# Optimization experiments

Hardware: AMD Instinct MI355X
Metric: run time of the kernel (lower is better)

## Reference

```python
"""Hybrid chunk-causal streaming-encoder block (Hymba-style parallel head groups).

One layer (DEPTH=1) over x: (BATCH, SEQ, D_MODEL) float32 -> (BATCH, SEQ, D_MODEL).
16 learned meta tokens are prepended (positions 0..15, their own leading chunk),
then per layer:
  h += 1/2 * SwiGLU_1(RMSNorm(h))                        (macaron half-step FFN)
  u  = RMSNorm(h); P = u @ W_in                           (one combined projection)
  head group A (512 cols of mixing width): differential attention, QK-norm, ALiBi,
      block-causal chunk mask, 128-query blocks
  head group B (512 cols): RWKV-7 time mixing (token shift, data-dependent decay,
      generalised delta-rule vector state, bonus term, gate)
  h += concat(A, B) @ W_out                               (one output projection)
  h += 1/2 * SwiGLU_2(RMSNorm(h))
Meta positions are dropped from the output.
"""
import math
import jax, jax.numpy as jnp
from jax import lax

D_MODEL = 1024
BATCH = 8
SEQ = 2048
DEPTH = 1

CHUNK = 64
N_META = 16
Q_BLOCK = 128
D_MIX = D_MODEL
ATTN_WIDTH = D_MIX // 2
RWKV_WIDTH = D_MIX - ATTN_WIDTH
DA_HEAD_DIM = 64
DA_HEADS = ATTN_WIDTH // (2 * DA_HEAD_DIM)
RW_HEAD_DIM = 64
RW_HEADS = RWKV_WIDTH // RW_HEAD_DIM
W_LORA = 64
A_LORA = 64
G_LORA = 128
ATTN_COLS = 3 * ATTN_WIDTH
RW_COLS = 3 * RWKV_WIDTH + W_LORA + A_LORA + G_LORA
IN_COLS = ATTN_COLS + RW_COLS
D_FF = ((8 * D_MODEL // 3 + 255) // 256) * 256
RMS_EPS = 1e-6
GN_EPS = 64e-5


def rms_norm(x, g):
    xf = x.astype(jnp.float32)
    y = xf * lax.rsqrt(jnp.mean(xf * xf, axis=-1, keepdims=True) + RMS_EPS)
    return (y * g.astype(jnp.float32)).astype(x.dtype)


def swiglu(x, w_gate, w_up, w_down):
    return (jax.nn.silu(x @ w_gate) * (x @ w_up)) @ w_down


def token_shift(x):
    return jnp.pad(x, ((0, 0), (1, 0), (0, 0)))[:, :-1]


def chunk_index(pos):
    return (pos - N_META) // CHUNK


def alibi_slopes(n_heads):
    return 2.0 ** (-8.0 * (jnp.arange(n_heads, dtype=jnp.float32) + 1.0) / n_heads)


def _diff_attn_block(q, qpos, k, v, kpos, slopes, lam):
    scale = DA_HEAD_DIM ** -0.5
    s = jnp.einsum('bqhcd,bkhcd->bhcqk', q, k).astype(jnp.float32) * scale
    dist = jnp.abs(qpos[:, None] - kpos[None, :]).astype(jnp.float32)
    s = s - slopes[None, :, None, None, None] * dist[None, None, None]
    visible = chunk_index(kpos)[None, :] <= chunk_index(qpos)[:, None]
    s = jnp.where(visible[None, None, None], s, -jnp.inf)
    p = jax.nn.softmax(s, axis=-1)
    attn = p[:, :, 0] - lam * p[:, :, 1]
    return jnp.einsum('bhqk,bkhe->bqhe', attn.astype(v.dtype), v)


def diff_attention_mixer(p, pos, slopes, q_gain, k_gain, lambda_vecs, out_gain, lam_init):
    B, L, _ = p.shape
    q, k, v = jnp.split(p, 3, axis=-1)
    q = rms_norm(q.reshape(B, L, DA_HEADS, 2, DA_HEAD_DIM), q_gain)
    k = rms_norm(k.reshape(B, L, DA_HEADS, 2, DA_HEAD_DIM), k_gain)
    v = v.reshape(B, L, DA_HEADS, 2 * DA_HEAD_DIM)
    lv = lambda_vecs.astype(jnp.float32)
    lam = jnp.exp(jnp.sum(lv[0] * lv[1])) - jnp.exp(jnp.sum(lv[2] * lv[3])) + lam_init

    def attend(qb, qpos):
        return _diff_attn_block(qb, qpos, k, v, pos, slopes, lam)

    y_meta = attend(q[:, :N_META], pos[:N_META])
    nb = (L - N_META) // Q_BLOCK
    qb = jnp.swapaxes(q[:, N_META:].reshape(B, nb, Q_BLOCK, DA_HEADS, 2, DA_HEAD_DIM), 0, 1)
    pb = pos[N_META:].reshape(nb, Q_BLOCK)
    y = lax.map(lambda args: attend(args[0], args[1]), (qb, pb))
    y = jnp.swapaxes(y, 0, 1).reshape(B, L - N_META, DA_HEADS, 2 * DA_HEAD_DIM)
    y = jnp.concatenate([y_meta, y], axis=1)
    y = rms_norm(y, out_gain) * (1.0 - lam_init)
    return y.reshape(B, L, ATTN_WIDTH)


def _heads(t):
    return t.reshape(t.shape[:-1] + (RW_HEADS, RW_HEAD_DIM))


def _rwkv7_scan(r, w, k, v, a, b):
    B, L, H, N = r.shape

    def step(S, inp):
        r_t, w_t, k_t, v_t, a_t, b_t = inp
        sa = jnp.einsum('bhij,bhj->bhi', S, a_t)
        S = (S * w_t[:, :, None, :] + sa[..., None] * b_t[:, :, None, :]
             + v_t[..., None] * k_t[:, :, None, :])
        return S, jnp.einsum('bhij,bhj->bhi', S, r_t)

    xs = tuple(jnp.swapaxes(t, 0, 1) for t in (r, w, k, v, a, b))
    _, y = lax.scan(step, jnp.zeros((B, H, N, N), jnp.float32), xs)
    return jnp.swapaxes(y, 0, 1)


def rwkv7_mixer(p, mu, w0, w_up, a0, a_up, g_up, k_k, k_a, r_k, ln_w, ln_b):
    B, L, _ = p.shape
    p = p + (token_shift(p) - p) * mu
    splits = [RWKV_WIDTH, 2 * RWKV_WIDTH, 3 * RWKV_WIDTH,
              3 * RWKV_WIDTH + W_LORA, 3 * RWKV_WIDTH + W_LORA + A_LORA]
    r, k, v, xw, xa, xg = jnp.split(p, splits, axis=-1)
    w_log = -jax.nn.softplus(-(w0 + jnp.tanh(xw) @ w_up).astype(jnp.float32)) - 0.5
    decay = jnp.exp(-jnp.exp(w_log))
    a = _heads(jax.nn.sigmoid((a0 + xa @ a_up).astype(jnp.float32)))
    g = jax.nn.sigmoid(xg) @ g_up
    kk = _heads((k * k_k).astype(jnp.float32))
    kk = kk / jnp.maximum(jnp.sqrt(jnp.sum(kk * kk, axis=-1, keepdims=True)), 1e-12)
    k_h = _heads(k.astype(jnp.float32)) * (1.0 + (a - 1.0) * _heads(k_a.astype(jnp.float32)))
    r_h = _heads(r.astype(jnp.float32))
    v_h = _heads(v.astype(jnp.float32))
    y = _rwkv7_scan(r_h, _heads(decay), k_h, v_h, -kk, kk * a)
    mean = jnp.mean(y, axis=-1, keepdims=True)
    var = jnp.mean(jnp.square(y - mean), axis=-1, keepdims=True)
    y = (y - mean) * lax.rsqrt(var + GN_EPS) * _heads(ln_w.astype(jnp.float32)) \
        + _heads(ln_b.astype(jnp.float32))
    y = y + jnp.sum(r_h * k_h * r_k.astype(jnp.float32), axis=-1, keepdims=True) * v_h
    return (y.reshape(B, L, RWKV_WIDTH) * g).astype(p.dtype)


def setup_inputs(seed: int = 0) -> dict:
    key = jax.random.key(seed)
    ks = jax.random.split(key, 28)
    f32 = jnp.float32

    def nrm(k, shape, scale):
        return jax.random.normal(k, shape, f32) * scale

    def gain(k, shape):
        return 1.0 + 0.02 * jax.random.normal(k, shape, f32)

    return {
        "x": nrm(ks[0], (BATCH, SEQ, D_MODEL), 1.0),
        "meta_tokens": nrm(ks[1], (N_META, D_MODEL), 1.0),
        "ffn1_norm": gain(ks[2], (DEPTH, D_MODEL)),
        "ffn1_gate": nrm(ks[3], (DEPTH, D_MODEL, D_FF), D_MODEL ** -0.5),
        "ffn1_up": nrm(ks[4], (DEPTH, D_MODEL, D_FF), D_MODEL ** -0.5),
        "ffn1_down": nrm(ks[5], (DEPTH, D_FF, D_MODEL), D_FF ** -0.5),
        "mix_norm": gain(ks[6], (DEPTH, D_MODEL)),
        "w_in": nrm(ks[7], (DEPTH, D_MODEL, IN_COLS), D_MODEL ** -0.5),
        "q_norm": gain(ks[8], (DEPTH, DA_HEAD_DIM)),
        "k_norm": gain(ks[9], (DEPTH, DA_HEAD_DIM)),
        "lambda_vecs": nrm(ks[10], (DEPTH, 4, DA_HEAD_DIM), 0.1),
        "attn_out_norm": gain(ks[11], (DEPTH, 2 * DA_HEAD_DIM)),
        "rw_mu": jax.random.uniform(ks[12], (DEPTH, RW_COLS), f32),
        "rw_w0": jax.random.uniform(ks[13], (DEPTH, RWKV_WIDTH), f32, minval=-5.0, maxval=-1.0),
        "rw_w_up": nrm(ks[14], (DEPTH, W_LORA, RWKV_WIDTH), 0.1),
        "rw_a0": nrm(ks[15], (DEPTH, RWKV_WIDTH), 0.1),
        "rw_a_up": nrm(ks[16], (DEPTH, A_LORA, RWKV_WIDTH), A_LORA ** -0.5),
        "rw_g_up": nrm(ks[17], (DEPTH, G_LORA, RWKV_WIDTH), G_LORA ** -0.5),
        "rw_k_k": 0.85 + nrm(ks[18], (DEPTH, RWKV_WIDTH), 0.05),
        "rw_k_a": 1.0 + nrm(ks[19], (DEPTH, RWKV_WIDTH), 0.05),
        "rw_r_k": nrm(ks[20], (DEPTH, RW_HEADS, RW_HEAD_DIM), 0.1),
        "rw_ln_w": gain(ks[21], (DEPTH, RWKV_WIDTH)),
        "rw_ln_b": nrm(ks[22], (DEPTH, RWKV_WIDTH), 0.02),
        "w_out": nrm(ks[23], (DEPTH, D_MIX, D_MODEL), D_MIX ** -0.5),
        "ffn2_norm": gain(ks[24], (DEPTH, D_MODEL)),
        "ffn2_gate": nrm(ks[25], (DEPTH, D_MODEL, D_FF), D_MODEL ** -0.5),
        "ffn2_up": nrm(ks[26], (DEPTH, D_MODEL, D_FF), D_MODEL ** -0.5),
        "ffn2_down": nrm(ks[27], (DEPTH, D_FF, D_MODEL), D_FF ** -0.5),
    }


def reference(x, meta_tokens, ffn1_norm, ffn1_gate, ffn1_up, ffn1_down, mix_norm, w_in,
              q_norm, k_norm, lambda_vecs, attn_out_norm, rw_mu, rw_w0, rw_w_up, rw_a0,
              rw_a_up, rw_g_up, rw_k_k, rw_k_a, rw_r_k, rw_ln_w, rw_ln_b, w_out,
              ffn2_norm, ffn2_gate, ffn2_up, ffn2_down):
    B = x.shape[0]
    meta = jnp.broadcast_to(meta_tokens[None].astype(x.dtype), (B, N_META, D_MODEL))
    h = jnp.concatenate([meta, x], axis=1)
    L = h.shape[1]
    pos = jnp.arange(L, dtype=jnp.int32)
    slopes = alibi_slopes(DA_HEADS)
    for l in range(DEPTH):
        lam_init = 0.8 - 0.6 * math.exp(-0.3 * l)
        h = h + 0.5 * swiglu(rms_norm(h, ffn1_norm[l]), ffn1_gate[l], ffn1_up[l], ffn1_down[l])
        u = rms_norm(h, mix_norm[l])
        proj = u @ w_in[l]
        y_attn = diff_attention_mixer(proj[..., :ATTN_COLS], pos, slopes, q_norm[l], k_norm[l],
                                      lambda_vecs[l], attn_out_norm[l], lam_init)
        y_rwkv = rwkv7_mixer(proj[..., ATTN_COLS:], rw_mu[l], rw_w0[l], rw_w_up[l], rw_a0[l],
                             rw_a_up[l], rw_g_up[l], rw_k_k[l], rw_k_a[l], rw_r_k[l],
                             rw_ln_w[l], rw_ln_b[l])
        h = h + jnp.concatenate([y_attn, y_rwkv], axis=-1) @ w_out[l]
        h = h + 0.5 * swiglu(rms_norm(h, ffn2_norm[l]), ffn2_gate[l], ffn2_up[l], ffn2_down[l])
    return h[:, N_META:]
```

## Files before the change

kernel.hip:

```cpp
#include <hip/hip_runtime.h>
#include <hip/hip_cooperative_groups.h>
#include <cstdio>
#include <cstdint>
namespace cg = cooperative_groups;
namespace pg8 {
#define PG8_LAS __attribute__((address_space(3)))
typedef unsigned short bf16_t;
typedef short bf16x8 __attribute__((ext_vector_type(8)));
typedef float f32x4 __attribute__((ext_vector_type(4)));
typedef unsigned u32x4 __attribute__((ext_vector_type(4)));
constexpr int BM = 256, BK = 64, HALF = 128, HTB = HALF * BK * 2  , STAGE_BYTES = 8 * HTB, NXCD = 8, WGM = 8;

__host__ __device__ __forceinline__ int lds_byte(int r, int c) { const int st = (r >> 4) * 2 + (c >> 5), rr = r & 15, cc = c & 31, ob = rr * 64 + cc * 2; return st * 1024 + (ob ^ (((ob >> 9) & 1) << 5)); }
__host__ __device__ __forceinline__ void stage_rc(int b, int& R, int& C) { const int st = b / 1024, sb = b % 1024, swz = sb ^ (((sb >> 9) & 1) << 5); R = (st >> 1) * 16 + swz / 64; C = (st & 1) * 32 + (swz % 64) / 2; }
__host__ __device__ __forceinline__ int perm32(int rho) { const int n = rho >> 4, i = rho & 15; return 8 * (i >> 2) + 4 * n + (i & 3); }

struct Unit { int pm, pn; };
struct Gemm { const bf16_t* A; const bf16_t* Bt; int M, N, K; };

struct StaticOrder {
    int nM, nN, nwg, G, c;
    __host__ __device__ void init(int M, int N, int G_, int c_) { nM = M / BM; nN = N / BM; nwg = nM * nN; G = G_; c = c_; }
    __host__ __device__ bool next(int i, Unit& u) const {
        const long L = (long)i * G + c; if (L >= nwg) return false;
// ... 324 lines not shown
#define XB_XGEN(j)  (2304 + 64 * (j))
#define XB_TOP      3328
#define XB_TOPGEN   3392
#define XCD_BAR_WORDS 3456
#define XB_SPIN_CAP (1u << 18)

__device__ __forceinline__ unsigned xb_ld(unsigned* p)              { return __hip_atomic_load(p, __ATOMIC_RELAXED, __HIP_MEMORY_SCOPE_AGENT); }
__device__ __forceinline__ unsigned xb_add(unsigned* p, unsigned v) { return __hip_atomic_fetch_add(p, v, __ATOMIC_RELAXED, __HIP_MEMORY_SCOPE_AGENT); }
__device__ __forceinline__ unsigned xb_xcc_id() { return (unsigned)__builtin_amdgcn_s_getreg((3 << 11) | 20) & 0xFu; }
#define XB_SPIN(cond, bar) do { unsigned _sp = 0; while (cond) { __builtin_amdgcn_s_sleep(1); \
    if ((++_sp & 255u) == 0u) { if (xb_ld(&(bar)[XB_TMO])) break; if (_sp > XB_SPIN_CAP) { atomicAdd(&(bar)[XB_TMO], 1u); break; } } } } while (0)

struct XcdBarrier {
    unsigned* bar; unsigned x;
    volatile LAS unsigned* st;
};

__device__ __forceinline__ XcdBarrier xcd_barrier_post(unsigned* bar, volatile LAS unsigned* st) {
    XcdBarrier b; b.bar = bar; b.x = xb_xcc_id(); b.st = st;
    if (threadIdx.x == 0) (void)xb_add(&bar[XB_XCNT(b.x)], 1u);
    return b;
}
__device__ __forceinline__ void xcd_barrier_complete(unsigned* bar, unsigned x, unsigned& nloc, unsigned& nx) {
    const unsigned G = gridDim.x * gridDim.y * gridDim.z;
    unsigned sum, cnt, mine, sp = 0u;
    for (;;) {
        sum = 0u; cnt = 0u; mine = 0u;
#pragma unroll
        for (unsigned j = 0; j < 16; ++j) { const unsigned c = xb_ld(&bar[XB_XCNT(j)]); sum += c; cnt += (c > 0u) ? 1u : 0u; mine = (j == x) ? c : mine; }
        if (sum == G) break;
        __builtin_amdgcn_s_sleep(1);
        if ((++sp & 255u) == 0u) { if (xb_ld(&bar[XB_TMO])) break; if (sp > XB_SPIN_CAP) { atomicAdd(&bar[XB_TMO], 1u); break; } }
    }
    nloc = mine > 0u ? mine : 1u; nx = cnt > 0u ? cnt : 1u;
}

__device__ __forceinline__ void xcd_barrier(const XcdBarrier& b) {
    asm volatile("s_waitcnt vmcnt(0)" ::: "memory");
    __syncthreads();
    if (threadIdx.x == 0) {
        unsigned* bar = b.bar;
        __builtin_amdgcn_s_waitcnt(0);
        unsigned nloc = b.st[0], nx = b.st[1];
        if (nloc == 0u) { xcd_barrier_complete(bar, b.x, nloc, nx); b.st[0] = nloc; b.st[1] = nx; }
        const unsigned old = xb_add(&bar[XB_XSUB(b.x)], 1u);
        const unsigned gen = old / nloc;
        if (old + 1u == (gen + 1u) * nloc) {
            __builtin_amdgcn_fence(__ATOMIC_RELEASE, "agent");
            asm volatile("s_waitcnt vmcnt(0)" ::: "memory");
            const unsigned og = xb_add(&bar[XB_TOP], 1u);
            const unsigned tg = og / nx;
            if (og + 1u == (tg + 1u) * nx) xb_add(&bar[XB_TOPGEN], 1u);
            else XB_SPIN(xb_ld(&bar[XB_TOPGEN]) == tg, bar);
            __builtin_amdgcn_fence(__ATOMIC_ACQUIRE, "agent");
            xb_add(&bar[XB_XGEN(b.x)], 1u);
            asm volatile("s_waitcnt vmcnt(0)" ::: "memory");
        } else {
            XB_SPIN(xb_ld(&bar[XB_XGEN(b.x)]) == gen, bar);
            __builtin_amdgcn_fence(__ATOMIC_ACQUIRE, "agent");
            asm volatile("s_waitcnt vmcnt(0)" ::: "memory");
        }
    }
    __syncthreads();
}

__device__ __forceinline__ f32x4 meta_tile(const bf16* __restrict__ A, int lda, const bf16* __restrict__ Brow, int K, int lane) {
    const int fr = lane & 15, fq = lane >> 4; const bf16* ap = A + (size_t)fr * lda + 8 * fq; const bf16* bp = Brow + (size_t)fr * K + 8 * fq;
    f32x4 acc = (f32x4){0.f, 0.f, 0.f, 0.f};
#pragma unroll 8
    for (int k = 0; k < K; k += 32) acc = __builtin_amdgcn_mfma_f32_16x16x32_bf16(*(const bf16x8*)(bp + k), *(const bf16x8*)(ap + k), acc, 0, 0, 0);
    return acc;
}
__device__ __forceinline__ int meta_task(int t_per_block_wave, int wid, int G) { return (G - 1 - (int)blockIdx.x) * NWAVES + wid; }
__device__ __forceinline__ void meta_gu1(const Params& P, int wid, int G, int lane) {
    const int fr = lane & 15, fq = lane >> 4; unsigned char* ws = P.ws;
    const bf16* A = (const bf16*)(ws + OFF_RA) + (size_t)MMAIN * DM; const bf16* W = (const bf16*)(ws + OFF_WGU1); bf16* ACT = (bf16*)(ws + OFF_ACT);
    for (int t = meta_task(0, wid, G); t < DFF / 16; t += G * NWAVES) {
        const int n0 = 16 * t; const bf16* gr = W + (size_t)(256 * (n0 / 128) + (n0 % 128)) * DM;
        const f32x4 g = meta_tile(A, DM, gr, DM, lane), u = meta_tile(A, DM, gr + (size_t)128 * DM, DM, lane);
        u32x2 w; w.x = pk2(pg8::silu_f(g[0]) * u[0], pg8::silu_f(g[1]) * u[1]); w.y = pk2(pg8::silu_f(g[2]) * u[2], pg8::silu_f(g[3]) * u[3]);
        *(u32x2*)(ACT + (size_t)(MMAIN + fr) * DFF + n0 + 4 * fq) = w;
    }
}
__device__ __forceinline__ void meta_d1(const Params& P, int wid, int G, int lane) {
    const int fr = lane & 15, fq = lane >> 4; unsigned char* ws = P.ws;
    const bf16* A = (const bf16*)(ws + OFF_ACT) + (size_t)MMAIN * DFF; const bf16* W = (const bf16*)(ws + OFF_WD1); bf16* HB = (bf16*)(ws + OFF_RA); float* ss1 = (float*)(ws + OFF_SS1);
    for (int t = wid * G + (int)blockIdx.x; t < DM / 16; t += G * NWAVES) {
        const int n0 = 16 * t; const f32x4 a = meta_tile(A, DFF, W + (size_t)n0 * DFF, DFF, lane);
        const f32x4 o = *(const f32x4*)(P.in[I_META] + (size_t)fr * DM + n0 + 4 * fq) + a * 0.5f;
        u32x2 w; w.x = pk2(o[0], o[1]); w.y = pk2(o[2], o[3]); *(u32x2*)(HB + (size_t)(MMAIN + fr) * DM + n0 + 4 * fq) = w;
        float ss = (o[0] * o[0] + o[1] * o[1]) + (o[2] * o[2] + o[3] * o[3]); ss += __shfl_xor(ss, 16); ss += __shfl_xor(ss, 32);
        if (fq == 0) atomicAdd(ss1 + MMAIN + fr, ss);
    }
}
__device__ __forceinline__ void meta_win(const Params& P, int wid, int G, int lane) {
    const int fr = lane & 15, fq = lane >> 4; unsigned char* ws = P.ws;
    const bf16* A = (const bf16*)(ws + OFF_RA) + (size_t)MMAIN * DM; const bf16* W = (const bf16*)(ws + OFF_WIN); bf16* PB = (bf16*)(ws + OFF_RB); const float* ss1 = (const float*)(ws + OFF_SS1);
    for (int t = meta_task(0, wid, G); t < INC / 16; t += G * NWAVES) {
        const int n0 = 16 * t; f32x4 a = meta_tile(A, DM, W + (size_t)n0 * DM, DM, lane);
        a = a * __builtin_amdgcn_rsqf(ss1[MMAIN + fr] * (1.0f / 1024.0f) + 1e-6f);
        const int pt = n0 >= 3072 ? 6 : (n0 >> 9), ld = pt == 6 ? 256 : 512, colt = n0 - (pt == 6 ? 3072 : (pt << 9));
        u32x2 w; w.x = pk2(a[0], a[1]); w.y = pk2(a[2], a[3]); *(u32x2*)(PB + (size_t)pt * PIECE_E + (size_t)(MMAIN + fr) * ld + colt + 4 * fq) = w;
    }
}

constexpr float QSCALE = 0.125f * 1.44269504f;
__device__ __forceinline__ u32x4 qk_norm_vals(u32x4 raw, const float* __restrict__ gain, float scale, int lane) {
    float x[8];
#pragma unroll
    for (int i = 0; i < 4; ++i) { x[2 * i] = bf2f(raw[i] & 0xffffu); x[2 * i + 1] = bf2f(raw[i] >> 16); }
    float ss = 0.f;
#pragma unroll
    for (int i = 0; i < 8; ++i) ss += x[i] * x[i];
    ss += __shfl_xor(ss, 1); ss += __shfl_xor(ss, 2); ss += __shfl_xor(ss, 4);
    const float rstd = scale * __builtin_amdgcn_rsqf(ss * (1.0f / 64.0f) + 1e-6f);
    const f32x4 g0 = *(const f32x4*)(gain + 8 * (lane & 7)), g1 = *(const f32x4*)(gain + 8 * (lane & 7) + 4);
    u32x4 o; o.x = pk2(x[0] * rstd * g0[0], x[1] * rstd * g0[1]); o.y = pk2(x[2] * rstd * g0[2], x[3] * rstd * g0[3]);
    o.z = pk2(x[4] * rstd * g1[0], x[5] * rstd * g1[1]); o.w = pk2(x[6] * rstd * g1[2], x[7] * rstd * g1[3]);
    return o;
}
__device__ __forceinline__ void prepA_phase(const Params& P, int gw, int wid, int G, int NGW, int lane) {
    bf16* PQ = (bf16*)(P.ws + OFF_PQ); bf16* PK = (bf16*)(P.ws + OFF_PK); const bf16* PV = (const bf16*)(P.ws + OFF_PV); bf16* Vt = (bf16*)(P.ws + OFF_VT);
    for (int row0 = 4 * gw; row0 < MVALID; row0 += 4 * NGW) {
        u32x4 rk[4];
#pragma unroll
        for (int r = 0; r < 4; ++r) rk[r] = *(const u32x4*)(PK + (size_t)(row0 + r) * 512 + 8 * lane);
#pragma unroll
        for (int r = 0; r < 4; ++r) *(u32x4*)(PK + (size_t)(row0 + r) * 512 + 8 * lane) = qk_norm_vals(rk[r], P.in[I_KN], 1.0f, lane);
    }
    for (int it = wid * G + (int)blockIdx.x; it < 32 * 33; it += NGW) {
        const int bh = it / 33, j = it % 33, b = bh >> 2, hh = bh & 3, pos = 64 * j + lane; const bool valid = pos < LPOS;
        const int row = rowof(b, valid ? pos : 0);
        const u32x4* src = (const u32x4*)(PV + (size_t)row * 512 + hh * 128);
        u32x4 v[16];
#pragma unroll
        for (int i = 0; i < 16; ++i) v[i] = valid ? src[i] : (u32x4){0u, 0u, 0u, 0u};
        bf16* dst = Vt + (size_t)bh * 128 * VT_LD + pos;
#pragma unroll
        for (int i = 0; i < 16; ++i)
#pragma unroll
            for (int jj = 0; jj < 8; ++jj) { const unsigned w = v[i][jj >> 1]; dst[(size_t)(8 * i + jj) * VT_LD] = (bf16)((jj & 1) ? (w >> 16) : (w & 0xffffu)); }
    }
}

__device__ __forceinline__ void att_qk(const LAS unsigned char* Kb, const bf16x8 (&qf)[2][2], int nst, int j, int qpos, float slope2, int fr, int fq, f32x4 (&sc)[2][4]) {
    constexpr int KSTR = 272;
#pragma unroll
    for (int st = 0; st < 4; ++st) {
        if (st < nst) {
            const float d0 = (float)(qpos - (64 * j + 16 * st + 4 * fq));
            f32x4 s0;
#pragma unroll
            for (int e = 0; e < 4; ++e) s0[e] = -slope2 * __builtin_fabsf(d0 - (float)e) - 12.0f;
            f32x4 s1 = s0;
#pragma unroll
            for (int ks = 0; ks < 2; ++ks) {
                const bf16x8 k0 = *(const LAS bf16x8*)(Kb + (16 * st + fr) * KSTR + (32 * ks + 8 * fq) * 2);
                const bf16x8 k1 = *(const LAS bf16x8*)(Kb + (16 * st + fr) * KSTR + (64 + 32 * ks + 8 * fq) * 2);
                s0 = __builtin_amdgcn_mfma_f32_16x16x32_bf16(k0, qf[0][ks], s0, 0, 0, 0);
                s1 = __builtin_amdgcn_mfma_f32_16x16x32_bf16(k1, qf[1][ks], s1, 0, 0, 0);
            }
            sc[0][st] = s0; sc[1][st] = s1;
        }
    }
}
__device__ __forceinline__ void att_pv(const LAS unsigned char* Vb, int nst, const f32x4 (&sc)[2][4], f32x4 (&O)[2][8], float& l0, float& l1, int fr, int fq) {
    constexpr int VSTR = 144;
    if (nst <= 0) return;
    unsigned pw[2][4][2];
#pragma unroll
    for (int st = 0; st < 4; ++st) {
        if (st < nst) {
            float p0[4], p1[4];
#pragma unroll
            for (int e = 0; e < 4; ++e) { p0[e] = __builtin_amdgcn_exp2f(sc[0][st][e]); p1[e] = __builtin_amdgcn_exp2f(sc[1][st][e]); l0 += p0[e]; l1 += p1[e]; }
// ... 115 lines not shown
}
__device__ __forceinline__ u32x4 pkh8(const float (&x)[8]) { typedef _Float16 h16x8 __attribute__((ext_vector_type(8))); h16x8 h = (h16x8){(h16)x[0], (h16)x[1], (h16)x[2], (h16)x[3], (h16)x[4], (h16)x[5], (h16)x[6], (h16)x[7]}; return __builtin_bit_cast(u32x4, h); }
__device__ __forceinline__ u32x2 pkh4(float a, float b, float c, float d) { h16x4 h = (h16x4){(h16)a, (h16)b, (h16)c, (h16)d}; return __builtin_bit_cast(u32x2, h); }
__device__ __forceinline__ void prepR_phase(const Params& P, int wid, int G, int NGW, int lane) {
    const int fr = lane & 15, fq = lane >> 4; unsigned char* ws = P.ws;
    const bf16* PR = (const bf16*)(ws + OFF_PR); const bf16* PKR = (const bf16*)(ws + OFF_PKR); const bf16* PVR = (const bf16*)(ws + OFF_PVR); const bf16* PX = (const bf16*)(ws + OFF_PX);
    const bf16* LW = (const bf16*)(ws + OFF_LW); const bf16* LA = (const bf16*)(ws + OFF_LA); const bf16* LG = (const bf16*)(ws + OFF_LG);
    h16* SR = (h16*)(ws + OFF_SR); h16* SK = (h16*)(ws + OFF_SK); h16* SKK = (h16*)(ws + OFF_SKK); h16* SB = (h16*)(ws + OFF_SB); h16* SE = (h16*)(ws + OFF_SE); h16* SV = (h16*)(ws + OFF_SV); h16* SG = (h16*)(ws + OFF_SG);
    float* BON = (float*)(ws + OFF_BONUS);
    const float* mu = P.in[I_MU];
    for (int it = wid * G + (int)blockIdx.x; it < (MMAIN / 16) * 2 + 8; it += NGW) {
        const bool mt = it >= (MMAIN / 16) * 2; const int h0 = mt ? it - (MMAIN / 16) * 2 : 4 * (it & 1), nh = mt ? 1 : 4; const int row_raw = (mt ? MMAIN : 16 * (it >> 1)) + fr; const bool valid = row_raw < MVALID; const int row = valid ? row_raw : 0;
        const int prow = (row >= MMAIN) ? (row == MMAIN ? -1 : row - 1) : ((row & (SEQ - 1)) == 0 ? MVALID - 1 : row - 1);
        bf16x8 xwf[2], xaf[2], xgf[4];
#pragma unroll
        for (int ks = 0; ks < 8; ++ks) {
            const int col = 32 * ks + 8 * fq; float p[8], pp[8]; ld8(PX + (size_t)row * 256 + col, true, p); ld8(PX + (size_t)(prow < 0 ? 0 : prow) * 256 + col, prow >= 0, pp);
            const f32x4 m0 = *(const f32x4*)(mu + 1536 + col), m1 = *(const f32x4*)(mu + 1536 + col + 4); float x[8];
#pragma unroll
            for (int e = 0; e < 8; ++e) { const float m = e < 4 ? m0[e & 3] : m1[e & 3]; x[e] = p[e] + (pp[e] - p[e]) * m; }
            if (ks < 2) {
#pragma unroll
                for (int e = 0; e < 8; ++e) { const float t = __expf(-2.0f * __builtin_fabsf(x[e])); const float th = (1.0f - t) * __builtin_amdgcn_rcpf(1.0f + t); x[e] = x[e] < 0.f ? -th : th; }
            } else if (ks >= 4) {
#pragma unroll
                for (int e = 0; e < 8; ++e) x[e] = __builtin_amdgcn_rcpf(1.0f + __expf(-x[e]));
            }
            const u32x4 w = (u32x4){pk2(x[0], x[1]), pk2(x[2], x[3]), pk2(x[4], x[5]), pk2(x[6], x[7])};
            const bf16x8 f = __builtin_bit_cast(bf16x8, w);
            if (ks < 2) xwf[ks] = f; else if (ks < 4) xaf[ks - 2] = f; else xgf[ks - 4] = f;
        }
#pragma unroll 1
        for (int h = h0; h < h0 + nh; ++h) {
            f32x4 wacc[4], aacc[4], gacc[4];
#pragma unroll
            for (int nt = 0; nt < 4; ++nt) {
                wacc[nt] = (f32x4){0.f, 0.f, 0.f, 0.f}; aacc[nt] = wacc[nt]; gacc[nt] = wacc[nt];
                const int chr = h * 64 + 16 * (fr >> 2) + 4 * nt + (fr & 3);
#pragma unroll
                for (int ks = 0; ks < 2; ++ks) {
                    const bf16x8 bw = *(const bf16x8*)(LW + (size_t)chr * 64 + 32 * ks + 8 * fq), ba = *(const bf16x8*)(LA + (size_t)chr * 64 + 32 * ks + 8 * fq);
                    wacc[nt] = __builtin_amdgcn_mfma_f32_16x16x32_bf16(bw, xwf[ks], wacc[nt], 0, 0, 0);
                    aacc[nt] = __builtin_amdgcn_mfma_f32_16x16x32_bf16(ba, xaf[ks], aacc[nt], 0, 0, 0);
                }
#pragma unroll
                for (int ks = 0; ks < 4; ++ks) {
                    const bf16x8 bg = *(const bf16x8*)(LG + (size_t)chr * 128 + 32 * ks + 8 * fq);
                    gacc[nt] = __builtin_amdgcn_mfma_f32_16x16x32_bf16(bg, xgf[ks], gacc[nt], 0, 0, 0);
                }
            }
            float kk[4][4], as[4][4], sskk = 0.f, bon = 0.f;
            const int col16 = h * 64 + 16 * fq;
#pragma unroll
            for (int hf = 0; hf < 2; ++hf) {
                const int col = col16 + 8 * hf; float r8[8], k8[8], v8[8], pp[8];
                { ld8(PR + (size_t)row * 512 + col, true, r8); ld8(PR + (size_t)(prow < 0 ? 0 : prow) * 512 + col, prow >= 0, pp); const f32x4 m0 = *(const f32x4*)(mu + col), m1 = *(const f32x4*)(mu + col + 4);
#pragma unroll
                  for (int e = 0; e < 8; ++e) r8[e] += (pp[e] - r8[e]) * (e < 4 ? m0[e & 3] : m1[e & 3]); }
                { ld8(PKR + (size_t)row * 512 + col, true, k8); ld8(PKR + (size_t)(prow < 0 ? 0 : prow) * 512 + col, prow >= 0, pp); const f32x4 m0 = *(const f32x4*)(mu + 512 + col), m1 = *(const f32x4*)(mu + 512 + col + 4);
#pragma unroll
                  for (int e = 0; e < 8; ++e) k8[e] += (pp[e] - k8[e]) * (e < 4 ? m0[e & 3] : m1[e & 3]); }
                { ld8(PVR + (size_t)row * 512 + col, true, v8); ld8(PVR + (size_t)(prow < 0 ? 0 : prow) * 512 + col, prow >= 0, pp); const f32x4 m0 = *(const f32x4*)(mu + 1024 + col), m1 = *(const f32x4*)(mu + 1024 + col + 4);
#pragma unroll
                  for (int e = 0; e < 8; ++e) v8[e] += (pp[e] - v8[e]) * (e < 4 ? m0[e & 3] : m1[e & 3]); }
                float ev[8], kh[8], gg[8];
#pragma unroll
                for (int q = 0; q < 2; ++q) {
                    const int nt = 2 * hf + q;
                    const f32x4 w0 = *(const f32x4*)(P.in[I_W0] + col + 4 * q), a0 = *(const f32x4*)(P.in[I_A0] + col + 4 * q), kkw = *(const f32x4*)(P.in[I_KK] + col + 4 * q), kaw = *(const f32x4*)(P.in[I_KA] + col + 4 * q), rkw = *(const f32x4*)(P.in[I_RK] + col + 4 * q);
#pragma unroll
                    for (int e = 0; e < 4; ++e) {
                        const int i8 = 4 * q + e;
                        const float xs = -(w0[e] + wacc[nt][e]);
                        const float sp = fmaxf(xs, 0.f) + __logf(1.0f + __expf(-__builtin_fabsf(xs)));
                        ev[i8] = __expf(-sp - 0.5f);
                        const float a = __builtin_amdgcn_rcpf(1.0f + __expf(-(a0[e] + aacc[nt][e])));
                        as[nt][e] = a; kk[nt][e] = k8[i8] * kkw[e]; sskk += kk[nt][e] * kk[nt][e];
                        kh[i8] = k8[i8] * (1.0f + (a - 1.0f) * kaw[e]);
                        bon += r8[i8] * kh[i8] * rkw[e];
                        gg[i8] = gacc[nt][e];
                    }
                }
                if (valid) { const size_t o = (size_t)row * 512 + col;
                    *(u32x4*)(SE + o) = pkh8(ev); *(u32x4*)(SV + o) = pkh8(v8); *(u32x4*)(SG + o) = pkh8(gg); }
            }
            sskk += __shfl_xor(sskk, 16); sskk += __shfl_xor(sskk, 32); bon += __shfl_xor(bon, 16); bon += __shfl_xor(bon, 32);
            const float inv = __builtin_amdgcn_rsqf(fmaxf(sskk, 1e-24f));
            if (valid) {
#pragma unroll
                for (int hf = 0; hf < 2; ++hf) { const size_t o = (size_t)row * 512 + col16 + 8 * hf; float kn[8], bb[8];
#pragma unroll
                    for (int i8 = 0; i8 < 8; ++i8) { const int nt = 2 * hf + (i8 >> 2), e = i8 & 3; kn[i8] = kk[nt][e] * inv; bb[i8] = kn[i8] * as[nt][e]; }
                    float aa[8];
#pragma unroll
                    for (int i8 = 0; i8 < 8; ++i8) aa[i8] = as[2 * hf + (i8 >> 2)][i8 & 3];
                    *(u32x4*)(SKK + o) = pkh8(kn); *(u32x4*)(SK + o) = pkh8(aa); }
                if (fq == 0) BON[(size_t)row * 8 + h] = bon;
            }
        }
    }
}

constexpr int TC = 32, RECB = 1616, SBUF = TC * RECB, YOFF = 2 * SBUF;
struct ScanRegs { u32x2 raw[6]; u32x2 rr[3]; u32x2 rk[3]; u32x2 rv; };
__device__ __forceinline__ void scan_gload(const Params& P, ScanRegs& R, int b, int h, int rg, int ck, int ll) {
    const unsigned char* ws = P.ws;
    const h16* arr[3] = {(const h16*)(ws + OFF_SE), (const h16*)(ws + OFF_SK)  , (const h16*)(ws + OFF_SKK)};
    const int sub = ll & 15, p = ll >> 4;
#pragma unroll
    for (int i = 0; i < 6; ++i) { const int t = 2 * p + (i & 1), a = i >> 1; int pos = TC * ck + t; pos = pos < LPOS ? pos : LPOS - 1;
        R.raw[i] = *(const u32x2*)(arr[a] + (size_t)rowof(b, pos) * 512 + h * 64 + 4 * sub); }
    { const bf16* PRb = (const bf16*)(ws + OFF_PR);
#pragma unroll
      for (int k = 0; k < 3; ++k) { const int pos = TC * ck + 2 * p - 1 + k; const int pc = pos < 0 ? 0 : (pos < LPOS ? pos : LPOS - 1);
          const size_t o_ = (size_t)rowof(b, pc) * 512 + h * 64 + 4 * sub; const u32x2 v = *(const u32x2*)(PRb + o_), vk = *(const u32x2*)((const bf16*)(ws + OFF_PKR) + o_);
          R.rr[k] = pos < 0 ? (u32x2){0u, 0u} : v; R.rk[k] = pos < 0 ? (u32x2){0u, 0u} : vk; } }
    { const int l2 = ll & 127, t = l2 >> 2, q = l2 & 3; int pos = TC * ck + t; pos = pos < LPOS ? pos : LPOS - 1; R.rv = *(const u32x2*)((const h16*)(ws + OFF_SV) + (size_t)rowof(b, pos) * 512 + h * 64 + 16 * rg + 4 * q); }
}
__device__ __forceinline__ f32x4 h4f(u32x2 r) { const h16x4 hv = __builtin_bit_cast(h16x4, r); return (f32x4){(float)hv[0], (float)hv[1], (float)hv[2], (float)hv[3]}; }
__device__ __forceinline__ f32x4 b4f(u32x2 r) { return (f32x4){__uint_as_float(r.x << 16), __uint_as_float(r.x & 0xffff0000u), __uint_as_float(r.y << 16), __uint_as_float(r.y & 0xffff0000u)}; }
__device__ __forceinline__ void scan_cvt_write(const Params& P, int h, const ScanRegs& R, LAS unsigned char* buf, int ll) {
    const int sub = ll & 15, p = ll >> 4;
    f32x4 f[5][2];
#pragma unroll
    for (int st = 0; st < 2; ++st) { f[0][st] = h4f(R.raw[st]); f[2][st] = h4f(R.raw[4 + st]); }
    { const f32x4 muk = *(const f32x4*)(P.in[I_MU] + 512 + h * 64 + 4 * sub), ka4 = *(const f32x4*)(P.in[I_KA] + h * 64 + 4 * sub), km = b4f(R.rk[0]), k0 = b4f(R.rk[1]), k1 = b4f(R.rk[2]);
      const f32x4 a0_ = h4f(R.raw[2]), a1_ = h4f(R.raw[3]), kl0 = k0 + (km - k0) * muk, kl1 = k1 + (k0 - k1) * muk;
      f[1][0] = kl0 * ((a0_ - 1.0f) * ka4 + 1.0f); f[1][1] = kl1 * ((a1_ - 1.0f) * ka4 + 1.0f); f[3][0] = f[2][0] * a0_; f[3][1] = f[2][1] * a1_; }
    { const f32x4 mu = *(const f32x4*)(P.in[I_MU] + h * 64 + 4 * sub), pm = b4f(R.rr[0]), p0 = b4f(R.rr[1]), p1 = b4f(R.rr[2]); f[4][0] = p0 + (pm - p0) * mu; f[4][1] = p1 + (p0 - p1) * mu; }
#pragma unroll
    for (int st = 0; st < 2; ++st) { f[0][st][0] = __expf(-f[0][st][0]); f[0][st][1] = __expf(-f[0][st][1]); f[0][st][2] = __expf(-f[0][st][2]); f[0][st][3] = __expf(-f[0][st][3]); }
    LAS unsigned char* r0 = buf + (2 * p) * RECB + sub * 16; LAS unsigned char* r1 = r0 + RECB;
#pragma unroll
    for (int a = 0; a < 5; ++a) { *(LAS f32x4*)(r0 + a * 256) = f[a][0]; *(LAS f32x4*)(r1 + a * 256) = f[a][1]; }
    *(LAS f32x4*)(r0 + 1344) = f[0][0] * f[2][1];
    float be = (f[3][0][0] * f[2][1][0] + f[3][0][1] * f[2][1][1]) + (f[3][0][2] * f[2][1][2] + f[3][0][3] * f[2][1][3]);
    float ka = (f[1][0][0] * f[2][1][0] + f[1][0][1] * f[2][1][1]) + (f[1][0][2] * f[2][1][2] + f[1][0][3] * f[2][1][3]);
    be = row16_allsum(be); ka = row16_allsum(ka);
    if (sub == 0) { typedef float f32x2v __attribute__((ext_vector_type(2))); *(LAS f32x2v*)(buf + (2 * p) * RECB + 1600) = (f32x2v){be, ka}; }
    if (ll < 128) { const int t = ll >> 2, q = ll & 3; *(LAS f32x4*)(buf + t * RECB + 1280 + q * 16) = h4f(R.rv); }
}
__device__ __forceinline__ void scan_flush(const Params& P, const LAS unsigned char* yb, int b, int h, int rg, int ck, int ll) {
    if (ll < 128) { const int t = ll >> 2, q = ll & 3, pos = TC * ck + t;
        if (pos >= NMETA && pos < LPOS) { h16* Y = (h16*)(P.ws + OFF_Y); const f32x4 yv = *(const LAS f32x4*)(yb + t * 64 + q * 16); *(u32x2*)(Y + (size_t)(b * SEQ + pos - NMETA) * 512 + h * 64 + 16 * rg + 4 * q) = pkh4(yv[0], yv[1], yv[2], yv[3]); } }
}
#define SC_BAR() do { asm volatile("s_waitcnt lgkmcnt(0)" ::: "memory"); __builtin_amdgcn_s_barrier(); asm volatile("" ::: "memory"); } while (0)
__device__ __forceinline__ float dot4(f32x4 a, f32x4 b) { return __builtin_fmaf(a[3], b[3], __builtin_fmaf(a[2], b[2], __builtin_fmaf(a[1], b[1], a[0] * b[0]))); }
__device__ __forceinline__ void scan_phase(const Params& P, LAS unsigned char* lds, int tid, int wid, int lane) {
    constexpr int NCK = (LPOS + TC - 1) / TC;
    typedef float f32x2v __attribute__((ext_vector_type(2)));
    const int vcu_ = (gridDim.x % 8 == 0) ? ((int)blockIdx.x % 8) * ((int)gridDim.x / 8) + (int)blockIdx.x / 8 : (int)blockIdx.x;
    for (int it = vcu_; it < 256; it += gridDim.x) {
        const int bh = it >> 2, rg = it & 3, b = bh >> 3, h = bh & 7;
        f32x4 S = (f32x4){0.f, 0.f, 0.f, 0.f};
        const int jq = lane & 15, il = 4 * wid + (lane >> 4), ll = tid - 256;
        ScanRegs R;
        SC_BAR();
        if (wid >= 4) { scan_gload(P, R, b, h, rg, 0, ll); scan_cvt_write(P, h, R, lds, ll); scan_gload(P, R, b, h, rg, 1, ll); }
        SC_BAR();
        for (int ck = 0; ck < NCK; ++ck) {
            const int nsteps = (LPOS - TC * ck) < TC ? (LPOS - TC * ck) : TC;
            if (wid >= 4) {
                if (ck + 1 < NCK) { scan_cvt_write(P, h, R, lds + ((ck + 1) & 1) * SBUF, ll); scan_gload(P, R, b, h, rg, ck + 2 < NCK ? ck + 2 : NCK - 1, ll); }
                if (ck > 0) scan_flush(P, lds + YOFF + ((ck - 1) & 1) * 2048, b, h, rg, ck - 1, ll);
            } else {
                const LAS unsigned char* buf = lds + (ck & 1) * SBUF + jq * 16; const LAS unsigned char* vbuf = lds + (ck & 1) * SBUF + 1280 + il * 4; const LAS unsigned char* sbuf = lds + (ck & 1) * SBUF + 1600;
                LAS float* yb = (LAS float*)(lds + YOFF + (ck & 1) * 2048);
                f32x4 w0[2], kh0[2], kk0[2], b0[2], r0[2], wk0[2], w1[2], kh1[2], b1[2], r1[2]; float v0[2], v1[2]; f32x2v bk[2];
#define SC_LOADP(s, t) do { const LAS unsigned char* e_ = buf + (t) * RECB; const LAS unsigned char* o_ = e_ + RECB; \
                    w0[s] = *(const LAS f32x4*)(e_); kh0[s] = *(const LAS f32x4*)(e_ + 256); kk0[s] = *(const LAS f32x4*)(e_ + 512); b0[s] = *(const LAS f32x4*)(e_ + 768); r0[s] = *(const LAS f32x4*)(e_ + 1024); wk0[s] = *(const LAS f32x4*)(e_ + 1344); \
                    w1[s] = *(const LAS f32x4*)(o_); kh1[s] = *(const LAS f32x4*)(o_ + 256); b1[s] = *(const LAS f32x4*)(o_ + 768); r1[s] = *(const LAS f32x4*)(o_ + 1024); \
                    v0[s] = *(const LAS float*)(vbuf + (t) * RECB); v1[s] = *(const LAS float*)(vbuf + (t) * RECB + RECB); bk[s] = *(const LAS f32x2v*)(sbuf + (t) * RECB); } while (0)
                SC_LOADP(0, 0);
                for (int t0 = 0; t0 < nsteps; t0 += 16) {
                    float ykeep = 0.f;
#pragma unroll
                    for (int u = 0; u < 8; ++u) {
                        SC_LOADP((u + 1) & 1, t0 + 2 * u + 2);
                        const int s = u & 1;
                        float dA = dot4(S, kk0[s]), dB = dot4(S, wk0[s]);
                        dA = row16_allsum(dA); dB = row16_allsum(dB);
                        const float sa0 = -dA;
                        const f32x4 S0 = S * w0[s] + (b0[s] * sa0 + kh0[s] * v0[s]);
                        const float sa1 = -(dB + sa0 * bk[s].x + v0[s] * bk[s].y);
                        const f32x4 S1 = S0 * w1[s] + (b1[s] * sa1 + kh1[s] * v1[s]);
                        float y0 = dot4(S0, r0[s]), y1 = dot4(S1, r1[s]);
                        y0 = row16_allsum(y0); y1 = row16_allsum(y1);
                        ykeep = (jq == 2 * u) ? y0 : ykeep; ykeep = (jq == 2 * u + 1) ? y1 : ykeep;
                        S = S1;
                    }
                    yb[(t0 + jq) * 16 + il] = ykeep;
                }
#undef SC_LOADP
            }
            SC_BAR();
        }
        if (wid >= 4) scan_flush(P, lds + YOFF + ((NCK - 1) & 1) * 2048, b, h, rg, NCK - 1, ll);
    }
}

__device__ __forceinline__ void post_phase(const Params& P, int gw, int NGW, int lane) {
    const h16* __restrict__ Y = (const h16*)(P.ws + OFF_Y); const h16* __restrict__ SV = (const h16*)(P.ws + OFF_SV); const h16* __restrict__ SG = (const h16*)(P.ws + OFF_SG); const float* __restrict__ BON = (const float*)(P.ws + OFF_BONUS); bf16* __restrict__ CAT = (bf16*)(P.ws + OFF_RA);
    const int q = lane & 15;
#pragma unroll 4
    for (int g = gw * 4 + (lane >> 4); g < MMAIN * 8; g += NGW * 4) {
        const int row = g >> 3, h = g & 7, col = h * 64 + 4 * q; const size_t o = (size_t)row * 512 + col;
        const f32x4 y = h4f(*(const u32x2*)(Y + o));
        const float mean = row16_allsum((y[0] + y[1]) + (y[2] + y[3])) * (1.0f / 64.0f);
        const f32x4 d = y - mean;
        const float var = row16_allsum((d[0] * d[0] + d[1] * d[1]) + (d[2] * d[2] + d[3] * d[3])) * (1.0f / 64.0f);
        const float rstd = __builtin_amdgcn_rsqf(var + 64e-5f);
        const h16x4 vv = __builtin_bit_cast(h16x4, *(const u32x2*)(SV + o)), gg = __builtin_bit_cast(h16x4, *(const u32x2*)(SG + o));
        const f32x4 lw = *(const f32x4*)(P.in[I_LNW] + col), lb = *(const f32x4*)(P.in[I_LNB] + col); const float bon = BON[(size_t)row * 8 + h];
        float r[4];
#pragma unroll
        for (int e = 0; e < 4; ++e) r[e] = (d[e] * rstd * lw[e] + lb[e] + bon * (float)vv[e]) * (float)gg[e];
        u32x2 w; w.x = pk2(r[0], r[1]); w.y = pk2(r[2], r[3]);
        *(u32x2*)(CAT + (size_t)row * 1024 + 512 + col) = w;
    }
}

#ifndef N_PHASES_PER_LAUNCH
#define N_PHASES_PER_LAUNCH 0
#endif
constexpr int NPHASE = 14;
__global__ void __launch_bounds__(NTHREADS, 2) mega(Params P, int ph_lo, int ph_hi) {
    extern __shared__ __attribute__((aligned(16))) unsigned char lds_raw[];
    LAS unsigned char* lds = (LAS unsigned char*)lds_raw;
    cg::grid_group grid = cg::this_grid();
    const int tid = threadIdx.x, lane = tid & 63, wid = __builtin_amdgcn_readfirstlane(tid >> 6);
    const int G = gridDim.x, gw = blockIdx.x * NWAVES + wid, NGW = G * NWAVES;
    unsigned char* ws = P.ws;
    volatile LAS unsigned* MISC = (volatile LAS unsigned*)(lds + 131072);
    if (tid < 4) MISC[tid] = 0u;
    __syncthreads();
    const XcdBarrier xbar = xcd_barrier_post((unsigned*)(ws + OFF_BAR), MISC);
    if (ph_lo < 0) grid.sync();
#define SEAM(k) do { if ((k) + 1 < ph_hi) xcd_barrier(xbar); } while (0)
#define IN(k) (ph_lo <= (k) && (k) < ph_hi)
#ifndef PROBE_DUP
#define PROBE_DUP 0
#endif
#define REP(k) for (int rep_ = 0; rep_ < 1 + ((PROBE_DUP >> (k)) & 1); ++rep_)
    float* ss1 = (float*)(ws + OFF_SS1); float* ss2 = (float*)(ws + OFF_SS2);
    if (IN(0)) REP(0) { p0_prologue(P, lds, gw, NGW, wid, lane); SEAM(0); }
    if (IN(1)) REP(1) { pg8::Gemm g{(const bf16*)(ws + OFF_RA), (const bf16*)(ws + OFF_WGU1), MMAIN, 2 * DFF, DM}; pg8::StaticOrder S; S.init(MMAIN, 2 * DFF, G, (int)blockIdx.x);
        pg8::EpiSwiGLU E{(bf16*)(ws + OFF_ACT), DFF, nullptr}; pg8::gemm_phase<pg8::EpiSwiGLU, pg8::StaticOrder, true, true>(lds, g, S, E); meta_gu1(P, wid, G, lane); conv_idle(P, lds, 1, (MMAIN / 256) * (2 * DFF / 256), G, wid, lane); SEAM(1); }
    if (IN(2)) { pg8::Gemm g{(const bf16*)(ws + OFF_ACT), (const bf16*)(ws + OFF_WD1), MMAIN, DM, DFF}; pg8::StaticOrder S; S.init(MMAIN, DM, G, (int)blockIdx.x);
        pg8::EpiResid E{nullptr, (const bf16*)(ws + OFF_RA), (const float*)(ws + OFF_RMS0), nullptr, (bf16*)P.out, ss1, 0.5f};     pg8::gemm_phase<pg8::EpiResid, pg8::StaticOrder, true, true>(lds, g, S, E); meta_d1(P, wid, G, lane); SEAM(2); }
    if (IN(4)) REP(4) { pg8::Gemm g{(const bf16*)P.out, (const bf16*)(ws + OFF_WIN), MMAIN, INC, DM}; pg8::StaticOrder S; S.init(MMAIN, INC, G, (int)blockIdx.x);
        pg8::EpiProj E{(bf16*)(ws + OFF_RB), PIECE_E, ss1}; pg8::gemm_phase<pg8::EpiProj, pg8::StaticOrder, true, true>(lds, g, S, E); meta_win(P, wid, G, lane); conv_idle(P, lds, 2, (MMAIN / 256) * (INC / 256), G, wid, lane); SEAM(4); }
    if (IN(5)) { prepA_phase(P, gw, wid, G, NGW, lane); SEAM(5); }
    if (IN(6)) REP(6) { attn_phase(P, lds, tid, wid, lane); SEAM(6); }
    if (IN(7)) REP(7) { prepR_phase(P, wid, G, NGW, lane); SEAM(7); }
    if (IN(8)) REP(8) { scan_phase(P, lds, tid, wid, lane); SEAM(8); }
    if (IN(9)) REP(9) { post_phase(P, gw, NGW, lane); SEAM(9); }
    if (IN(10)) { pg8::Gemm g{(const bf16*)(ws + OFF_RA), (const bf16*)(ws + OFF_WOUT), MMAIN, DM, DM}; pg8::StaticOrder S; S.init(MMAIN, DM, G, (int)blockIdx.x);
        pg8::EpiResid E{nullptr, (const bf16*)P.out, nullptr, nullptr, (bf16*)(ws + OFF_HB2), ss2, 1.0f}; pg8::gemm_phase<pg8::EpiResid, pg8::StaticOrder, true, true>(lds, g, S, E); SEAM(10); }
    if (IN(12)) REP(12) { pg8::Gemm g{(const bf16*)(ws + OFF_HB2), (const bf16*)(ws + OFF_WGU2), MMAIN, 2 * DFF, DM}; pg8::StaticOrder S; S.init(MMAIN, 2 * DFF, G, (int)blockIdx.x);
        pg8::EpiSwiGLU E{(bf16*)(ws + OFF_ACT), DFF, ss2}; pg8::gemm_phase<pg8::EpiSwiGLU, pg8::StaticOrder, true, true>(lds, g, S, E); conv_idle(P, lds, 3, (MMAIN / 256) * (2 * DFF / 256), G, wid, lane); SEAM(12); }
    if (IN(13)) { pg8::Gemm g{(const bf16*)(ws + OFF_ACT), (const bf16*)(ws + OFF_WD2), MMAIN, DM, DFF}; pg8::StaticOrder S; S.init(MMAIN, DM, G, (int)blockIdx.x);
        pg8::EpiResid E{nullptr, (const bf16*)(ws + OFF_HB2), nullptr, P.out, nullptr, nullptr, 0.5f}; pg8::gemm_phase<pg8::EpiResid, pg8::StaticOrder, true, true>(lds, g, S, E); }
#undef SEAM
#undef IN
}

extern "C" void kernel_launch(void* const* d_in, const int* in_sizes, int n_in, void* d_out, int out_size, void* d_ws, size_t ws_size, hipStream_t stream) {
    static int grid = 0;
    if (grid == 0) {
        if (n_in != 28 || out_size != MMAIN * DM || ws_size < WS_END) { fprintf(stderr, "kernel_launch: unexpected shapes (n_in %d out %d ws %zu)\n", n_in, out_size, ws_size); grid = -1; return; }
        int dev = 0, cus = 0, per_cu = 0;
        (void)hipGetDevice(&dev); (void)hipDeviceGetAttribute(&cus, hipDeviceAttributeMultiprocessorCount, dev);
        (void)hipFuncSetAttribute((const void*)mega, hipFuncAttributeMaxDynamicSharedMemorySize, LDS_BYTES);
        (void)hipOccupancyMaxActiveBlocksPerMultiprocessor(&per_cu, (const void*)mega, NTHREADS, LDS_BYTES);
        if (per_cu < 1) { fprintf(stderr, "kernel_launch: occupancy query says %d blocks per CU\n", per_cu); grid = -1; return; }
        grid = cus * (per_cu > 1 ? 1 : per_cu);
    }
    if (grid < 0) return;
    Params p{};
    for (int i = 0; i < 28; ++i) p.in[i] = (const float*)d_in[i];
    p.out = (float*)d_out; p.ws = (unsigned char*)d_ws;
    if (hipMemsetAsync((char*)d_ws + OFF_BAR, 0, 3456 * 4, stream) != hipSuccess) { fprintf(stderr, "kernel_launch: memset of the barrier words failed\n"); return; }
#if N_PHASES_PER_LAUNCH == 0
    int lo = 0, hi = NPHASE; void* args[] = {&p, &lo, &hi};
    hipError_t e = hipLaunchCooperativeKernel((const void*)mega, dim3(grid), dim3(NTHREADS), args, LDS_BYTES, stream);
    if (e != hipSuccess) fprintf(stderr, "cooperative launch failed: %s (grid %d)\n", hipGetErrorString(e), grid);
#else
    for (int k = 0; k < NPHASE; ++k) hipLaunchKernelGGL(mega, dim3(grid), dim3(NTHREADS), LDS_BYTES, stream, p, k, k + 1);
#endif
}
```

Measured before the change: 1.087 ms.

## Split meta down-proj over K across waves; precompute scan k-hat and b terms in prep

The meta-token down-projection now gives each block one output tile and splits the K dimension across its waves, reducing the partial sums through LDS with two block barriers per tile. Before, a single wave walked the full DFF. Separately, the RWKV prep phase now writes the adjusted key (kh) and the b=kn*a term directly, so the scan no longer reloads the token-shifted key pieces (PKR) or recomputes those values. The scan instead loads four precomputed half-precision arrays. The trade-offs are extra workspace traffic and barriers in the meta path against less scan-side loading and arithmetic.

```diff
diff --git a/kernel.hip b/kernel.hip
--- a/kernel.hip
+++ b/kernel.hip
@@ -430,15 +430,28 @@
         *(u32x2*)(ACT + (size_t)(MMAIN + fr) * DFF + n0 + 4 * fq) = w;
     }
 }
-__device__ __forceinline__ void meta_d1(const Params& P, int wid, int G, int lane) {
+__device__ __forceinline__ void meta_d1(const Params& P, LAS unsigned char* lds, int wid, int G, int lane) {
     const int fr = lane & 15, fq = lane >> 4; unsigned char* ws = P.ws;
     const bf16* A = (const bf16*)(ws + OFF_ACT) + (size_t)MMAIN * DFF; const bf16* W = (const bf16*)(ws + OFF_WD1); bf16* HB = (bf16*)(ws + OFF_RA); float* ss1 = (float*)(ws + OFF_SS1);
-    for (int t = wid * G + (int)blockIdx.x; t < DM / 16; t += G * NWAVES) {
-        const int n0 = 16 * t; const f32x4 a = meta_tile(A, DFF, W + (size_t)n0 * DFF, DFF, lane);
-        const f32x4 o = *(const f32x4*)(P.in[I_META] + (size_t)fr * DM + n0 + 4 * fq) + a * 0.5f;
-        u32x2 w; w.x = pk2(o[0], o[1]); w.y = pk2(o[2], o[3]); *(u32x2*)(HB + (size_t)(MMAIN + fr) * DM + n0 + 4 * fq) = w;
-        float ss = (o[0] * o[0] + o[1] * o[1]) + (o[2] * o[2] + o[3] * o[3]); ss += __shfl_xor(ss, 16); ss += __shfl_xor(ss, 32);
-        if (fq == 0) atomicAdd(ss1 + MMAIN + fr, ss);
+    LAS f32x4* part = (LAS f32x4*)lds;
+    for (int t = (int)blockIdx.x; t < DM / 16; t += G) {
+        const int n0 = 16 * t, k0 = wid * (DFF / NWAVES);
+        const bf16* ap = A + (size_t)fr * DFF + k0 + 8 * fq; const bf16* bp = W + (size_t)(n0 + fr) * DFF + k0 + 8 * fq;
+        f32x4 acc = (f32x4){0.f, 0.f, 0.f, 0.f};
+#pragma unroll
+        for (int k = 0; k < DFF / NWAVES; k += 32) acc = __builtin_amdgcn_mfma_f32_16x16x32_bf16(*(const bf16x8*)(bp + k), *(const bf16x8*)(ap + k), acc, 0, 0, 0);
+        part[wid * 64 + lane] = acc;
+        __syncthreads();
+        if (wid == 0) {
+            f32x4 a = part[lane];
+#pragma unroll
+            for (int w = 1; w < NWAVES; ++w) a = a + part[w * 64 + lane];
+            const f32x4 o = *(const f32x4*)(P.in[I_META] + (size_t)fr * DM + n0 + 4 * fq) + a * 0.5f;
+            u32x2 w2; w2.x = pk2(o[0], o[1]); w2.y = pk2(o[2], o[3]); *(u32x2*)(HB + (size_t)(MMAIN + fr) * DM + n0 + 4 * fq) = w2;
+            float ss = (o[0] * o[0] + o[1] * o[1]) + (o[2] * o[2] + o[3] * o[3]); ss += __shfl_xor(ss, 16); ss += __shfl_xor(ss, 32);
+            if (fq == 0) atomicAdd(ss1 + MMAIN + fr, ss);
+        }
+        __syncthreads();
     }
 }
 __device__ __forceinline__ void meta_win(const Params& P, int wid, int G, int lane) {
@@ -720,7 +733,7 @@
                     }
                 }
                 if (valid) { const size_t o = (size_t)row * 512 + col;
-                    *(u32x4*)(SE + o) = pkh8(ev); *(u32x4*)(SV + o) = pkh8(v8); *(u32x4*)(SG + o) = pkh8(gg); }
+                    *(u32x4*)(SK + o) = pkh8(kh); *(u32x4*)(SE + o) = pkh8(ev); *(u32x4*)(SV + o) = pkh8(v8); *(u32x4*)(SG + o) = pkh8(gg); }
             }
             sskk += __shfl_xor(sskk, 16); sskk += __shfl_xor(sskk, 32); bon += __shfl_xor(bon, 16); bon += __shfl_xor(bon, 32);
             const float inv = __builtin_amdgcn_rsqf(fmaxf(sskk, 1e-24f));
@@ -729,10 +742,7 @@
                 for (int hf = 0; hf < 2; ++hf) { const size_t o = (size_t)row * 512 + col16 + 8 * hf; float kn[8], bb[8];
 #pragma unroll
                     for (int i8 = 0; i8 < 8; ++i8) { const int nt = 2 * hf + (i8 >> 2), e = i8 & 3; kn[i8] = kk[nt][e] * inv; bb[i8] = kn[i8] * as[nt][e]; }
-                    float aa[8];
-#pragma unroll
-                    for (int i8 = 0; i8 < 8; ++i8) aa[i8] = as[2 * hf + (i8 >> 2)][i8 & 3];
-                    *(u32x4*)(SKK + o) = pkh8(kn); *(u32x4*)(SK + o) = pkh8(aa); }
+                    *(u32x4*)(SKK + o) = pkh8(kn); *(u32x4*)(SB + o) = pkh8(bb); }
                 if (fq == 0) BON[(size_t)row * 8 + h] = bon;
             }
         }
@@ -740,19 +750,18 @@
 }
 
 constexpr int TC = 32, RECB = 1616, SBUF = TC * RECB, YOFF = 2 * SBUF;
-struct ScanRegs { u32x2 raw[6]; u32x2 rr[3]; u32x2 rk[3]; u32x2 rv; };
+struct ScanRegs { u32x2 raw[8]; u32x2 rr[3]; u32x2 rv; };
 __device__ __forceinline__ void scan_gload(const Params& P, ScanRegs& R, int b, int h, int rg, int ck, int ll) {
     const unsigned char* ws = P.ws;
-    const h16* arr[3] = {(const h16*)(ws + OFF_SE), (const h16*)(ws + OFF_SK)  , (const h16*)(ws + OFF_SKK)};
+    const h16* arr[4] = {(const h16*)(ws + OFF_SE), (const h16*)(ws + OFF_SK), (const h16*)(ws + OFF_SKK), (const h16*)(ws + OFF_SB)};
     const int sub = ll & 15, p = ll >> 4;
 #pragma unroll
-    for (int i = 0; i < 6; ++i) { const int t = 2 * p + (i & 1), a = i >> 1; int pos = TC * ck + t; pos = pos < LPOS ? pos : LPOS - 1;
+    for (int i = 0; i < 8; ++i) { const int t = 2 * p + (i & 1), a = i >> 1; int pos = TC * ck + t; pos = pos < LPOS ? pos : LPOS - 1;
         R.raw[i] = *(const u32x2*)(arr[a] + (size_t)rowof(b, pos) * 512 + h * 64 + 4 * sub); }
     { const bf16* PRb = (const bf16*)(ws + OFF_PR);
 #pragma unroll
       for (int k = 0; k < 3; ++k) { const int pos = TC * ck + 2 * p - 1 + k; const int pc = pos < 0 ? 0 : (pos < LPOS ? pos : LPOS - 1);
-          const size_t o_ = (size_t)rowof(b, pc) * 512 + h * 64 + 4 * sub; const u32x2 v = *(const u32x2*)(PRb + o_), vk = *(const u32x2*)((const bf16*)(ws + OFF_PKR) + o_);
-          R.rr[k] = pos < 0 ? (u32x2){0u, 0u} : v; R.rk[k] = pos < 0 ? (u32x2){0u, 0u} : vk; } }
+          const u32x2 v = *(const u32x2*)(PRb + (size_t)rowof(b, pc) * 512 + h * 64 + 4 * sub); R.rr[k] = pos < 0 ? (u32x2){0u, 0u} : v; } }
     { const int l2 = ll & 127, t = l2 >> 2, q = l2 & 3; int pos = TC * ck + t; pos = pos < LPOS ? pos : LPOS - 1; R.rv = *(const u32x2*)((const h16*)(ws + OFF_SV) + (size_t)rowof(b, pos) * 512 + h * 64 + 16 * rg + 4 * q); }
 }
 __device__ __forceinline__ f32x4 h4f(u32x2 r) { const h16x4 hv = __builtin_bit_cast(h16x4, r); return (f32x4){(float)hv[0], (float)hv[1], (float)hv[2], (float)hv[3]}; }
@@ -761,10 +770,7 @@
     const int sub = ll & 15, p = ll >> 4;
     f32x4 f[5][2];
 #pragma unroll
-    for (int st = 0; st < 2; ++st) { f[0][st] = h4f(R.raw[st]); f[2][st] = h4f(R.raw[4 + st]); }
-    { const f32x4 muk = *(const f32x4*)(P.in[I_MU] + 512 + h * 64 + 4 * sub), ka4 = *(const f32x4*)(P.in[I_KA] + h * 64 + 4 * sub), km = b4f(R.rk[0]), k0 = b4f(R.rk[1]), k1 = b4f(R.rk[2]);
-      const f32x4 a0_ = h4f(R.raw[2]), a1_ = h4f(R.raw[3]), kl0 = k0 + (km - k0) * muk, kl1 = k1 + (k0 - k1) * muk;
-      f[1][0] = kl0 * ((a0_ - 1.0f) * ka4 + 1.0f); f[1][1] = kl1 * ((a1_ - 1.0f) * ka4 + 1.0f); f[3][0] = f[2][0] * a0_; f[3][1] = f[2][1] * a1_; }
+    for (int i = 0; i < 8; ++i) f[i >> 1][i & 1] = h4f(R.raw[i]);
     { const f32x4 mu = *(const f32x4*)(P.in[I_MU] + h * 64 + 4 * sub), pm = b4f(R.rr[0]), p0 = b4f(R.rr[1]), p1 = b4f(R.rr[2]); f[4][0] = p0 + (pm - p0) * mu; f[4][1] = p1 + (p0 - p1) * mu; }
 #pragma unroll
     for (int st = 0; st < 2; ++st) { f[0][st][0] = __expf(-f[0][st][0]); f[0][st][1] = __expf(-f[0][st][1]); f[0][st][2] = __expf(-f[0][st][2]); f[0][st][3] = __expf(-f[0][st][3]); }
@@ -885,7 +891,7 @@
     if (IN(1)) REP(1) { pg8::Gemm g{(const bf16*)(ws + OFF_RA), (const bf16*)(ws + OFF_WGU1), MMAIN, 2 * DFF, DM}; pg8::StaticOrder S; S.init(MMAIN, 2 * DFF, G, (int)blockIdx.x);
         pg8::EpiSwiGLU E{(bf16*)(ws + OFF_ACT), DFF, nullptr}; pg8::gemm_phase<pg8::EpiSwiGLU, pg8::StaticOrder, true, true>(lds, g, S, E); meta_gu1(P, wid, G, lane); conv_idle(P, lds, 1, (MMAIN / 256) * (2 * DFF / 256), G, wid, lane); SEAM(1); }
     if (IN(2)) { pg8::Gemm g{(const bf16*)(ws + OFF_ACT), (const bf16*)(ws + OFF_WD1), MMAIN, DM, DFF}; pg8::StaticOrder S; S.init(MMAIN, DM, G, (int)blockIdx.x);
-        pg8::EpiResid E{nullptr, (const bf16*)(ws + OFF_RA), (const float*)(ws + OFF_RMS0), nullptr, (bf16*)P.out, ss1, 0.5f};     pg8::gemm_phase<pg8::EpiResid, pg8::StaticOrder, true, true>(lds, g, S, E); meta_d1(P, wid, G, lane); SEAM(2); }
+        pg8::EpiResid E{nullptr, (const bf16*)(ws + OFF_RA), (const float*)(ws + OFF_RMS0), nullptr, (bf16*)P.out, ss1, 0.5f};     pg8::gemm_phase<pg8::EpiResid, pg8::StaticOrder, true, true>(lds, g, S, E); meta_d1(P, lds, wid, G, lane); SEAM(2); }
     if (IN(4)) REP(4) { pg8::Gemm g{(const bf16*)P.out, (const bf16*)(ws + OFF_WIN), MMAIN, INC, DM}; pg8::StaticOrder S; S.init(MMAIN, INC, G, (int)blockIdx.x);
         pg8::EpiProj E{(bf16*)(ws + OFF_RB), PIECE_E, ss1}; pg8::gemm_phase<pg8::EpiProj, pg8::StaticOrder, true, true>(lds, g, S, E); meta_win(P, wid, G, lane); conv_idle(P, lds, 2, (MMAIN / 256) * (INC / 256), G, wid, lane); SEAM(4); }
     if (IN(5)) { prepA_phase(P, gw, wid, G, NGW, lane); SEAM(5); }
```

Measured after the change: 1.082 ms. Within noise of the previous version (-0.5%).
